# Kernel optimization log

Hardware: AMD Instinct MI355X
Metric: run time of the kernel (lower is better)

## Reference

```python
"""Hybrid decoder layer: parallel head groups (sliding-window GQA with attention sinks || chunkwise retention),
then cross-attention into memory tokens, then a PEER product-key expert FFN, pre-RMSNorm residual trunk.

Inputs:  x (BATCH, SEQ, D_MODEL) f32, mem (BATCH, MEM_LEN, D_MODEL) f32, positions (BATCH, SEQ) int32,
         plus per-layer parameters stacked along a leading DEPTH axis.
Output:  (BATCH, SEQ, D_MODEL) final-RMSNorm-ed residual stream.
"""
import jax, jax.numpy as jnp
from jax import lax

D_MODEL = 2048
BATCH = 8
SEQ = 2048
DEPTH = 1

MEM_LEN = 256
EPS = 1e-6
GN_EPS = 1e-5
ROPE_THETA = 10000.0
HEAD_DIM = 64
ATT_Q_HEADS = 16
ATT_KV_HEADS = 2
ATT_WIDTH = ATT_Q_HEADS * HEAD_DIM
WINDOW = 128
BLOCK = 128
RET_HEADS = 4
RET_HEAD_DIM = 256
RET_WIDTH = RET_HEADS * RET_HEAD_DIM
RET_CHUNK = 128
MIX_WIDTH = ATT_WIDTH + RET_WIDTH
ATT_KV_WIDTH = ATT_KV_HEADS * HEAD_DIM
IN_COLS = ATT_WIDTH + 2 * ATT_KV_WIDTH + 4 * RET_WIDTH
XATT_HEADS = 4
XATT_HEAD_DIM = 128
XATT_WIDTH = XATT_HEADS * XATT_HEAD_DIM
PEER_HEADS = 8
PEER_N_KEYS = 128
PEER_N_EXPERTS = PEER_N_KEYS * PEER_N_KEYS
PEER_QUERY_DIM = 256
PEER_HALF_DIM = PEER_QUERY_DIM // 2
PEER_TOPK = 16
PEER_TOKEN_BLOCK = 128


def rmsnorm(x, g):
    xf = x.astype(jnp.float32)
    y = xf * lax.rsqrt(jnp.mean(xf * xf, axis=-1, keepdims=True) + EPS)
    return (y * g.astype(jnp.float32)).astype(x.dtype)


def rope(x, positions):
    dh = x.shape[-1]
    inv_freq = ROPE_THETA ** (-jnp.arange(0, dh, 2, dtype=jnp.float32) / dh)
    ang = positions.astype(jnp.float32)[..., None] * inv_freq
    cos = jnp.cos(ang)[:, :, None, :]
    sin = jnp.sin(ang)[:, :, None, :]
    xf = x.astype(jnp.float32)
    x1, x2 = xf[..., : dh // 2], xf[..., dh // 2:]
    out = jnp.concatenate([x1 * cos - x2 * sin, x2 * cos + x1 * sin], axis=-1)
    return out.astype(x.dtype)


def sliding_window_attention(q, k, v, sinks):
    B, S = q.shape[0], q.shape[1]
    nb = S // BLOCK
    G = ATT_Q_HEADS // ATT_KV_HEADS
    qb = q.reshape(B, nb, BLOCK, ATT_KV_HEADS, G, HEAD_DIM)
    kb = k.reshape(B, nb, BLOCK, ATT_KV_HEADS, HEAD_DIM)
    vb = v.reshape(B, nb, BLOCK, ATT_KV_HEADS, HEAD_DIM)
    pad = ((0, 0), (1, 0), (0, 0), (0, 0), (0, 0))
    kk = jnp.concatenate([jnp.pad(kb, pad)[:, :-1], kb], axis=2)
    vv = jnp.concatenate([jnp.pad(vb, pad)[:, :-1], vb], axis=2)
    scores = jnp.einsum('bnqhgd,bnkhd->bnhgqk', qb, kk).astype(jnp.float32) * (HEAD_DIM ** -0.5)
    qi = jnp.arange(BLOCK)[:, None] + BLOCK
    ki = jnp.arange(2 * BLOCK)[None, :]
    band = (qi - ki >= 0) & (qi - ki < WINDOW)
    blk = jnp.arange(nb)[:, None, None]
    valid = band[None] & ((blk > 0) | (ki[None] >= BLOCK))
    scores = jnp.where(valid[None, :, None, None], scores, -jnp.inf)
    sink = sinks.astype(jnp.float32).reshape(ATT_KV_HEADS, G)[None, None, :, :, None, None]
    sink = jnp.broadcast_to(sink, scores.shape[:-1] + (1,))
    probs = jax.nn.softmax(jnp.concatenate([scores, sink], axis=-1), axis=-1)[..., :-1]
    out = jnp.einsum('bnhgqk,bnkhd->bnqhgd', probs.astype(v.dtype), vv)
    return out.reshape(B, S, ATT_Q_HEADS, HEAD_DIM)


def retention(q, k, v):
    B, S = q.shape[0], q.shape[1]
    C = RET_CHUNK
    nc = S // C
    qc = q.astype(jnp.float32).reshape(B, nc, C, RET_HEADS, RET_HEAD_DIM)
    kc = k.astype(jnp.float32).reshape(B, nc, C, RET_HEADS, RET_HEAD_DIM) * (RET_HEAD_DIM ** -0.5)
    vc = v.astype(jnp.float32).reshape(B, nc, C, RET_HEADS, RET_HEAD_DIM)
    log_gamma = jnp.log1p(-jnp.exp2(-5.0 - jnp.arange(RET_HEADS, dtype=jnp.float32)))
    idx = jnp.arange(C, dtype=jnp.float32)
    diff = idx[:, None] - idx[None, :]
    decay = jnp.where(diff[None] >= 0, jnp.exp(jnp.maximum(diff, 0.0)[None] * log_gamma[:, None, None]), 0.0)
    inner = jnp.einsum('bnihd,bnjhd->bnhij', qc, kc) * decay[None, None]
    inner_out = jnp.einsum('bnhij,bnjhe->bnihe', inner, vc)
    zeta = jnp.exp((C - 1 - idx)[None, :] * log_gamma[:, None])
    xi = jnp.exp((idx + 1)[None, :] * log_gamma[:, None])
    kv = jnp.einsum('bnjhd,hj,bnjhe->bnhde', kc, zeta, vc)
    chunk_decay = jnp.exp(C * log_gamma)[None, :, None, None]

    def step(state, kv_n):
        return state * chunk_decay + kv_n, state

    init = jnp.zeros((B, RET_HEADS, RET_HEAD_DIM, RET_HEAD_DIM), jnp.float32)
    _, states = lax.scan(step, init, jnp.moveaxis(kv, 1, 0))
    states = jnp.moveaxis(states, 0, 1)
    cross = jnp.einsum('bnihd,hi,bnhde->bnihe', qc, xi, states)
    return (inner_out + cross).reshape(B, S, RET_HEADS, RET_HEAD_DIM)


def hybrid_mixer(xn, positions, w_in, sinks, att_gain, ret_gain, w_out):
    B, S, _ = xn.shape
    dt = xn.dtype
    h = xn @ w_in
    splits = [ATT_WIDTH, ATT_WIDTH + ATT_KV_WIDTH, ATT_WIDTH + 2 * ATT_KV_WIDTH]
    base = ATT_WIDTH + 2 * ATT_KV_WIDTH
    splits += [base + RET_WIDTH, base + 2 * RET_WIDTH, base + 3 * RET_WIDTH]
    qa, ka, va, qr, kr, vr, gr = jnp.split(h, splits, axis=-1)
    qa = rope(qa.reshape(B, S, ATT_Q_HEADS, HEAD_DIM), positions)
    ka = rope(ka.reshape(B, S, ATT_KV_HEADS, HEAD_DIM), positions)
    va = va.reshape(B, S, ATT_KV_HEADS, HEAD_DIM)
    oa = sliding_window_attention(qa, ka, va, sinks).astype(jnp.float32)
    oa = oa * lax.rsqrt(jnp.mean(oa * oa, axis=-1, keepdims=True) + EPS)
    oa = oa.reshape(B, S, ATT_WIDTH) * att_gain.astype(jnp.float32)
    qr = rope(qr.reshape(B, S, RET_HEADS, RET_HEAD_DIM), positions)
    kr = rope(kr.reshape(B, S, RET_HEADS, RET_HEAD_DIM), positions)
    vr = vr.reshape(B, S, RET_HEADS, RET_HEAD_DIM)
    orr = retention(qr, kr, vr)
    mu = jnp.mean(orr, axis=-1, keepdims=True)
    var = jnp.mean(jnp.square(orr - mu), axis=-1, keepdims=True)
    orr = ((orr - mu) * lax.rsqrt(var + GN_EPS)).reshape(B, S, RET_WIDTH) * ret_gain.astype(jnp.float32)
    orr = orr * jax.nn.silu(gr.astype(jnp.float32))
    y = jnp.concatenate([oa, orr], axis=-1).astype(dt)
    return y @ w_out


def memory_cross_attention(xn, memn, w_xq, w_xk, w_xv, w_xo):
    B, S, _ = xn.shape
    M = memn.shape[1]
    q = (xn @ w_xq).reshape(B, S, XATT_HEADS, XATT_HEAD_DIM)
    k = (memn @ w_xk).reshape(B, M, XATT_HEADS, XATT_HEAD_DIM)
    v = (memn @ w_xv).reshape(B, M, XATT_HEADS, XATT_HEAD_DIM)
    s = jnp.einsum('bshd,bmhd->bhsm', q, k).astype(jnp.float32) * (XATT_HEAD_DIM ** -0.5)
    p = jax.nn.softmax(s, axis=-1).astype(v.dtype)
    o = jnp.einsum('bhsm,bmhd->bshd', p, v).reshape(B, S, XATT_WIDTH)
    return o @ w_xo


def peer_ffn(xn, w_pq, sub_keys, expert_u, expert_v):
    B, S, D = xn.shape
    T = B * S
    xt = xn.reshape(T, D)
    q = (xt @ w_pq).reshape(T, PEER_HEADS, 2, PEER_HALF_DIM)
    s = jnp.einsum('thpd,hpkd->thpk', q, sub_keys).astype(jnp.float32)
    s1, i1 = lax.top_k(s[:, :, 0], PEER_TOPK)
    s2, i2 = lax.top_k(s[:, :, 1], PEER_TOPK)
    cand_s = (s1[..., :, None] + s2[..., None, :]).reshape(T, PEER_HEADS, PEER_TOPK * PEER_TOPK)
    cand_i = (i1[..., :, None] * PEER_N_KEYS + i2[..., None, :]).reshape(T, PEER_HEADS, PEER_TOPK * PEER_TOPK)
    top_s, top_pos = lax.top_k(cand_s, PEER_TOPK)
    experts = jnp.take_along_axis(cand_i, top_pos, axis=-1)
    gates = jax.nn.softmax(top_s, axis=-1).astype(xn.dtype)
    nblk = T // PEER_TOKEN_BLOCK
    hk = PEER_HEADS * PEER_TOPK

    def block(args):
        xb, eb, gb = args
        u = jnp.take(expert_u, eb, axis=0)
        act = jax.nn.gelu(jnp.einsum('tkd,td->tk', u, xb), approximate=False)
        v = jnp.take(expert_v, eb, axis=0)
        return jnp.einsum('tk,tkd->td', gb * act, v)

    y = lax.map(block, (xt.reshape(nblk, PEER_TOKEN_BLOCK, D),
                        experts.reshape(nblk, PEER_TOKEN_BLOCK, hk),
                        gates.reshape(nblk, PEER_TOKEN_BLOCK, hk)))
    return y.reshape(B, S, D)


def setup_inputs(seed: int = 0) -> dict:
    key = jax.random.key(seed)
    ks = jax.random.split(key, 24)
    nrm = jax.random.normal
    f32 = jnp.float32

    def gain(k, n):
        return 1.0 + 0.02 * nrm(k, (DEPTH, n), f32)

    x = nrm(ks[0], (BATCH, SEQ, D_MODEL), f32)
    mem = nrm(ks[1], (BATCH, MEM_LEN, D_MODEL), f32)
    offsets = jax.random.randint(ks[2], (BATCH, 1), 0, 4096, dtype=jnp.int32)
    positions = offsets + jnp.arange(SEQ, dtype=jnp.int32)[None, :]
    return {
        "x": x,
        "mem": mem,
        "positions": positions,
        "mix_norm_gain": gain(ks[3], D_MODEL),
        "w_in": nrm(ks[4], (DEPTH, D_MODEL, IN_COLS), f32) * D_MODEL ** -0.5,
        "att_sinks": nrm(ks[5], (DEPTH, ATT_Q_HEADS), f32),
        "att_out_gain": gain(ks[6], ATT_WIDTH),
        "ret_out_gain": gain(ks[7], RET_WIDTH),
        "w_out": nrm(ks[8], (DEPTH, MIX_WIDTH, D_MODEL), f32) * MIX_WIDTH ** -0.5,
        "cross_norm_gain": gain(ks[9], D_MODEL),
        "mem_norm_gain": gain(ks[10], D_MODEL),
        "w_xq": nrm(ks[11], (DEPTH, D_MODEL, XATT_WIDTH), f32) * D_MODEL ** -0.5,
        "w_xk": nrm(ks[12], (DEPTH, D_MODEL, XATT_WIDTH), f32) * D_MODEL ** -0.5,
        "w_xv": nrm(ks[13], (DEPTH, D_MODEL, XATT_WIDTH), f32) * D_MODEL ** -0.5,
        "w_xo": nrm(ks[14], (DEPTH, XATT_WIDTH, D_MODEL), f32) * XATT_WIDTH ** -0.5,
        "ffn_norm_gain": gain(ks[15], D_MODEL),
        "w_peer_q": nrm(ks[16], (DEPTH, D_MODEL, PEER_HEADS * PEER_QUERY_DIM), f32) * D_MODEL ** -0.5,
        "peer_sub_keys": nrm(ks[17], (DEPTH, PEER_HEADS, 2, PEER_N_KEYS, PEER_HALF_DIM), f32) * PEER_HALF_DIM ** -0.5,
        "peer_u": nrm(ks[18], (DEPTH, PEER_N_EXPERTS, D_MODEL), f32) * D_MODEL ** -0.5,
        "peer_v": nrm(ks[19], (DEPTH, PEER_N_EXPERTS, D_MODEL), f32) * (PEER_HEADS * PEER_TOPK) ** -0.5,
        "final_norm_gain": 1.0 + 0.02 * nrm(ks[20], (D_MODEL,), f32),
    }


def reference(x, mem, positions, mix_norm_gain, w_in, att_sinks, att_out_gain, ret_out_gain, w_out,
              cross_norm_gain, mem_norm_gain, w_xq, w_xk, w_xv, w_xo, ffn_norm_gain,
              w_peer_q, peer_sub_keys, peer_u, peer_v, final_norm_gain):
    for l in range(DEPTH):
        x = x + hybrid_mixer(rmsnorm(x, mix_norm_gain[l]), positions, w_in[l], att_sinks[l],
                             att_out_gain[l], ret_out_gain[l], w_out[l])
        x = x + memory_cross_attention(rmsnorm(x, cross_norm_gain[l]), rmsnorm(mem, mem_norm_gain[l]),
                                       w_xq[l], w_xk[l], w_xv[l], w_xo[l])
        x = x + peer_ffn(rmsnorm(x, ffn_norm_gain[l]), w_peer_q[l], peer_sub_keys[l], peer_u[l], peer_v[l])
    return rmsnorm(x, final_norm_gain)
```

## Files before the change

kernel.hip:

```cpp
#include <hip/hip_runtime.h>
#include <cstdio>
#include <cstdint>
#include <cmath>
#ifndef WGM_P1
#define WGM_P1 4
#endif
#ifndef WGM_P3
#define WGM_P3 4
#endif
#ifndef WGM_P4
#define WGM_P4 4
#endif
#ifndef WGM_P6
#define WGM_P6 4
#endif
#ifndef WGM_P7
#define WGM_P7 4
#endif
namespace pg8 {
#define PG8_LAS __attribute__((address_space(3)))
typedef unsigned short bf16_t;
typedef short bf16x8 __attribute__((ext_vector_type(8)));
typedef float f32x4 __attribute__((ext_vector_type(4)));
typedef unsigned u32x4 __attribute__((ext_vector_type(4)));
// ... 142 lines not shown
constexpr float C2Q = 0.125f * LOG2E;
constexpr float C3Q = 0.08838834764831845f * LOG2E;
constexpr size_t MiB = 1u << 20;
constexpr size_t WS_CTL = 0, CTL_ZERO_BYTES = 64 * 1024;
constexpr size_t WS_WIN = 2 * MiB, WS_WOUT = 23 * MiB, WS_WXQ = 31 * MiB, WS_WXKV = 33 * MiB, WS_WXO = 37 * MiB, WS_WPQ = 39 * MiB;
constexpr size_t WS_XB = 48 * MiB, WS_MEMB = 112 * MiB;
constexpr size_t WS_COSA = 120 * MiB, WS_SINA = 122 * MiB, WS_COSR = 124 * MiB, WS_SINR = 132 * MiB;
constexpr size_t WS_SS0 = 140 * MiB, WS_SS1 = WS_SS0 + 65536, WS_SS2 = WS_SS1 + 65536, WS_SSM = WS_SS2 + 65536;
constexpr size_t WS_KX = 141 * MiB, WS_VX = 143 * MiB, WS_QX = 145 * MiB, WS_OX = 161 * MiB, WS_EXP = 177 * MiB, WS_GATE = 185 * MiB;
constexpr size_t WS_Y = 193 * MiB;
constexpr size_t WS_QA = 257 * MiB, WS_KA = 289 * MiB, WS_VA = 293 * MiB, WS_QR = 297 * MiB, WS_KR = 329 * MiB, WS_VR = 361 * MiB, WS_GR = 393 * MiB;
constexpr size_t WS_UB = 425 * MiB, WS_VB = 457 * MiB, WS_SU = 489 * MiB, WS_SV = WS_SU + 65536;
constexpr size_t WS_END = 490 * MiB;

#define GAS __attribute__((address_space(1)))
#define LAS __attribute__((address_space(3)))
typedef unsigned short bf16_t;
typedef short bf16x8 __attribute__((ext_vector_type(8)));
typedef short v4i16 __attribute__((ext_vector_type(4)));
typedef float f32x4 __attribute__((ext_vector_type(4)));
typedef float f32x2 __attribute__((ext_vector_type(2)));
typedef unsigned u32x4 __attribute__((ext_vector_type(4)));
typedef unsigned u32x2 __attribute__((ext_vector_type(2)));
typedef __bf16 bf16x2_t __attribute__((ext_vector_type(2)));

__device__ __forceinline__ unsigned pk2(float lo, float hi) { f32x2 v = {lo, hi}; bf16x2_t b = __builtin_convertvector(v, bf16x2_t); return __builtin_bit_cast(unsigned, b); }
__device__ __forceinline__ float bf_lo(unsigned w) { return __uint_as_float(w << 16); }
__device__ __forceinline__ float bf_hi(unsigned w) { return __uint_as_float(w & 0xffff0000u); }
__device__ __forceinline__ float wave_sum(float v) {
#pragma unroll
    for (int o = 1; o < 64; o <<= 1) v += __shfl_xor(v, o);
    return v;
}

struct EpiP1 {
    static constexpr bool PERM = true;
    unsigned char* ws;
    __device__ __forceinline__ void operator()(const pg8::f32x4 (&acc)[2][2][4][2], const pg8::Unit& u, int wr, int wc, int fr, int fq) const {
        if (u.kind == 1) {
            const float* ssm = (const float*)(ws + WS_SSM);
            bf16_t* O = (bf16_t*)(ws + ((u.pn < 2) ? WS_KX : WS_VX)); const int cb = (u.pn & 1) * 256 + wc * 32 + 8 * fq;
#pragma unroll
            for (int ai = 0; ai < 2; ++ai)
#pragma unroll
                for (int m = 0; m < 4; ++m) { const int row = u.pm * 256 + ai * 128 + wr * 64 + m * 16 + fr; const float rs = rsqrtf(ssm[row] * (1.f / DM) + EPS);
#pragma unroll
                    for (int bj = 0; bj < 2; ++bj) { const f32x4 v0 = acc[ai][bj][m][0] * rs, v1 = acc[ai][bj][m][1] * rs;
                        u32x4 w; w.x = pk2(v0[0], v0[1]); w.y = pk2(v0[2], v0[3]); w.z = pk2(v1[0], v1[1]); w.w = pk2(v1[2], v1[3]);
                        *(u32x4*)(O + (size_t)row * 512 + cb + bj * 128) = w; } }
            return;
        }
        const float* ss0 = (const float*)(ws + WS_SS0);
        const int pn = u.pn;
        size_t ooff, ctoff, stoff; int pitch, colbase, i0, half, tw; float sc; bool rope;
        if (pn < 4)        { ooff = WS_QA; pitch = 1024; colbase = (4 * pn + wc) * 64; i0 = 8 * fq; half = 32; tw = 32; ctoff = WS_COSA; stoff = WS_SINA; sc = C2Q; rope = true; }
        else if (pn == 4)  { if (wc < 2) { ooff = WS_KA; colbase = wc * 64; rope = true; } else { ooff = WS_VA; colbase = (wc - 2) * 64; rope = false; }
                             pitch = 128; i0 = 8 * fq; half = 32; tw = 32; ctoff = WS_COSA; stoff = WS_SINA; sc = 1.f; }
        else { const int q = (pn - 5) >> 2, h = (pn - 5) & 3; ooff = WS_QR + (size_t)q * (32 * MiB); pitch = 1024; colbase = h * 256; i0 = 32 * wc + 8 * fq; half = 128; tw = 128; ctoff = WS_COSR; stoff = WS_SINR;
               sc = (q == 1) ? 0.0625f : 1.f; rope = (q < 2); }
        bf16_t* O = (bf16_t*)(ws + ooff); const float* ct = (const float*)(ws + ctoff); const float* st = (const float*)(ws + stoff);
#pragma unroll
        for (int ai = 0; ai < 2; ++ai)
#pragma unroll
            for (int m = 0; m < 4; ++m) { const int row = u.pm * 256 + ai * 128 + wr * 64 + m * 16 + fr; const float rs = rsqrtf(ss0[row] * (1.f / DM) + EPS) * sc;
                f32x4 a0 = acc[ai][0][m][0] * rs, a1 = acc[ai][0][m][1] * rs, b0 = acc[ai][1][m][0] * rs, b1 = acc[ai][1][m][1] * rs;
                if (rope) { const f32x4 c0 = *(const f32x4*)(ct + (size_t)row * tw + i0), c1 = *(const f32x4*)(ct + (size_t)row * tw + i0 + 4);
                            const f32x4 s0 = *(const f32x4*)(st + (size_t)row * tw + i0), s1 = *(const f32x4*)(st + (size_t)row * tw + i0 + 4);
                            const f32x4 o0 = a0 * c0 - b0 * s0, o1 = a1 * c1 - b1 * s1, p0 = b0 * c0 + a0 * s0, p1 = b1 * c1 + a1 * s1; a0 = o0; a1 = o1; b0 = p0; b1 = p1; }
                bf16_t* rp = O + (size_t)row * pitch + colbase + i0;
                u32x4 w; w.x = pk2(a0[0], a0[1]); w.y = pk2(a0[2], a0[3]); w.z = pk2(a1[0], a1[1]); w.w = pk2(a1[2], a1[3]); *(u32x4*)rp = w;
                w.x = pk2(b0[0], b0[1]); w.y = pk2(b0[2], b0[3]); w.z = pk2(b1[0], b1[1]); w.w = pk2(b1[2], b1[3]); *(u32x4*)(rp + half) = w; }
    }
};
struct EpiRes1 {
    static constexpr bool PERM = true;
    bf16_t* XB; float* ss;
    __device__ __forceinline__ void operator()(const pg8::f32x4 (&acc)[2][2][4][2], const pg8::Unit& u, int wr, int wc, int fr, int fq) const {
        const int col0 = u.pn * 256 + wc * 32 + 8 * fq;
#pragma unroll
        for (int ai = 0; ai < 2; ++ai) {
            u32x4 r[4][2];
#pragma unroll
            for (int m = 0; m < 4; ++m) { const size_t off = (size_t)(u.pm * 256 + ai * 128 + wr * 64 + m * 16 + fr) * DM + col0;
#pragma unroll
                for (int bj = 0; bj < 2; ++bj) r[m][bj] = *(const u32x4*)(XB + off + bj * 128); }
#pragma unroll
            for (int m = 0; m < 4; ++m) { const int row = u.pm * 256 + ai * 128 + wr * 64 + m * 16 + fr; const size_t off = (size_t)row * DM + col0; float s = 0.f;
#pragma unroll
                for (int bj = 0; bj < 2; ++bj) { const size_t o = off + bj * 128;
                    const u32x4 q = r[m][bj];
                    const f32x4 v0 = (f32x4){bf_lo(q.x), bf_hi(q.x), bf_lo(q.y), bf_hi(q.y)} + acc[ai][bj][m][0], v1 = (f32x4){bf_lo(q.z), bf_hi(q.z), bf_lo(q.w), bf_hi(q.w)} + acc[ai][bj][m][1];
                    u32x4 w; w.x = pk2(v0[0], v0[1]); w.y = pk2(v0[2], v0[3]); w.z = pk2(v1[0], v1[1]); w.w = pk2(v1[2], v1[3]); *(u32x4*)(XB + o) = w;
                    s += ((v0[0] * v0[0] + v0[1] * v0[1]) + (v0[2] * v0[2] + v0[3] * v0[3])) + ((v1[0] * v1[0] + v1[1] * v1[1]) + (v1[2] * v1[2] + v1[3] * v1[3])); }
                s += __shfl_xor(s, 16); s += __shfl_xor(s, 32);
                if (fq == 0) atomicAdd(ss + row, s); }
            asm volatile("" ::: "memory");
        }
    }
};
struct EpiRes2 {
    static constexpr bool PERM = true;
    bf16_t* XB; float* ss;
    __device__ __forceinline__ void operator()(const pg8::f32x4 (&acc)[2][2][4][2], const pg8::Unit& u, int wr, int wc, int fr, int fq) const {
        const int col0 = u.pn * 256 + wc * 32 + 8 * fq;
        u32x4 r[2][4][2];
#pragma unroll
        for (int ai = 0; ai < 2; ++ai)
#pragma unroll
            for (int m = 0; m < 4; ++m) { const size_t off = (size_t)(u.pm * 256 + ai * 128 + wr * 64 + m * 16 + fr) * DM + col0;
#pragma unroll
                for (int bj = 0; bj < 2; ++bj) r[ai][m][bj] = *(const u32x4*)(XB + off + bj * 128); }
#pragma unroll
        for (int ai = 0; ai < 2; ++ai)
#pragma unroll
            for (int m = 0; m < 4; ++m) { const int row = u.pm * 256 + ai * 128 + wr * 64 + m * 16 + fr; const size_t off = (size_t)row * DM + col0; float s = 0.f;
#pragma unroll
                for (int bj = 0; bj < 2; ++bj) { const size_t o = off + bj * 128; const u32x4 q = r[ai][m][bj];
// ... 143 lines not shown
__device__ __forceinline__ void swa_unit(LAS unsigned char* lds, int b, int n, int kvh, const bf16_t* QA, const bf16_t* KA, const bf16_t* VA,
                                         const float* sinks, const float* att_gain, bf16_t* Y) {
    constexpr int KS = 144;
    const int tid = threadIdx.x, lane = tid & 63, c = lane & 15, g = lane >> 4; const int w = __builtin_amdgcn_readfirstlane(tid >> 6);
    LAS unsigned char* Kl = lds; LAS unsigned char* Vl = lds + 256 * KS;
    for (int i = tid; i < 2048; i += 512) { const int key = i >> 3, ch = i & 7, pos = 128 * (n - 1) + key; u32x4 kv = {0u, 0u, 0u, 0u}, vv = {0u, 0u, 0u, 0u};
        if (pos >= 0) { const size_t off = (size_t)(b * SEQ + pos) * 128 + kvh * 64 + ch * 8; kv = *(const u32x4*)(KA + off); vv = *(const u32x4*)(VA + off); }
        *(LAS u32x4*)(Kl + key * KS + ch * 16) = kv; *(LAS u32x4*)(Vl + key * KS + ch * 16) = vv; }
    __syncthreads();
    const int hq = kvh * 8 + w; const float sink = sinks[hq] * LOG2E;
    bf16x8 qn[2];
#pragma unroll
    for (int ks = 0; ks < 2; ++ks) qn[ks] = *(const bf16x8*)(QA + (size_t)(b * SEQ + 128 * n + c) * 1024 + hq * 64 + ks * 32 + 8 * g);
    for (int a = 0; a < 8; ++a) {
        const int t = b * SEQ + 128 * n + 16 * a + c; const int kb0 = (a & ~1) * 16; const int qi = 128 + 16 * a + c;
        bf16x8 qf[2];
#pragma unroll
        for (int ks = 0; ks < 2; ++ks) { qf[ks] = qn[ks]; qn[ks] = *(const bf16x8*)(QA + (size_t)(t + (a < 7 ? 16 : 0)) * 1024 + hq * 64 + ks * 32 + 8 * g); }
        f32x4 s[10]; float m = sink;
#pragma unroll
        for (int blk = 0; blk < 10; ++blk) { const int key0 = kb0 + 16 * blk; f32x4 acc = {0.f, 0.f, 0.f, 0.f};
#pragma unroll
            for (int ks = 0; ks < 2; ++ks) { const bf16x8 kf = *(LAS const bf16x8*)(Kl + (key0 + c) * KS + (ks * 32 + 8 * g) * 2); acc = MFMA16(kf, qf[ks], acc); }
#pragma unroll
            for (int r = 0; r < 4; ++r) { const int j = key0 + 4 * g + r; const bool ok = (j <= qi) && (j > qi - 128) && (n > 0 || j >= 128);
                acc[r] = ok ? acc[r] : -INFINITY; m = fmaxf(m, acc[r]); }
            s[blk] = acc; }
        m = fmaxf(m, __shfl_xor(m, 16)); m = fmaxf(m, __shfl_xor(m, 32));
        float l = 0.f;
#pragma unroll
        for (int blk = 0; blk < 10; ++blk)
#pragma unroll
            for (int r = 0; r < 4; ++r) { const float p = __builtin_amdgcn_exp2f(s[blk][r] - m); s[blk][r] = p; l += p; }
        l += __shfl_xor(l, 16); l += __shfl_xor(l, 32); l += __builtin_amdgcn_exp2f(sink - m);
        f32x4 o[4];
#pragma unroll
        for (int db = 0; db < 4; ++db) o[db] = (f32x4){0.f, 0.f, 0.f, 0.f};
#pragma unroll
        for (int kp = 0; kp < 5; ++kp) { const bf16x8 pf = pack_p(s[2 * kp], s[2 * kp + 1]); const int key0 = kb0 + 32 * kp;
#pragma unroll
            for (int db = 0; db < 4; ++db) { const bf16x8 af = vt_frag(Vl + (key0 + 4 * g + (c >> 2)) * KS + (16 * db + 4 * (c & 3)) * 2, 16 * KS); o[db] = MFMA16(af, pf, o[db]); } }
        const float inv = 1.f / l; float q2 = 0.f;
#pragma unroll
        for (int db = 0; db < 4; ++db) { o[db] = o[db] * inv; q2 += (o[db][0] * o[db][0] + o[db][1] * o[db][1]) + (o[db][2] * o[db][2] + o[db][3] * o[db][3]); }
        q2 += __shfl_xor(q2, 16); q2 += __shfl_xor(q2, 32);
        const float rms = rsqrtf(q2 * (1.f / 64.f) + EPS);
#pragma unroll
        for (int db = 0; db < 4; ++db) { const int col = hq * 64 + 16 * db + 4 * g; const f32x4 gn = *(const f32x4*)(att_gain + col); const f32x4 v = o[db] * rms * gn;
            u32x2 wv; wv.x = pk2(v[0], v[1]); wv.y = pk2(v[2], v[3]); *(u32x2*)(Y + (size_t)t * DM + col) = wv; }
    }
    __syncthreads();
}

__device__ __forceinline__ void ret_unit(LAS unsigned char* lds, int b, int h, int qb, const bf16_t* QR, const bf16_t* KR, const bf16_t* VR, const bf16_t* GR,
                                         const float* ret_gain, bf16_t* Y) {
    constexpr int RS = 544, TB = 64 * RS;
    const int tid = threadIdx.x, lane = tid & 63, c = lane & 15, g = lane >> 4; const int w = __builtin_amdgcn_readfirstlane(tid >> 6);
    const int nt = 2 * qb + 2; const size_t rowb = (size_t)b * SEQ; const int hoff = h * 256;
    const int qpos = 128 * qb + 16 * w + c; const size_t t = rowb + qpos;
    const float lg = log2f(1.f - exp2f(-5.f - (float)h));
    bf16x8 qf[8];
#pragma unroll
    for (int ks = 0; ks < 8; ++ks) qf[ks] = *(const bf16x8*)(QR + t * 1024 + hoff + ks * 32 + 8 * g);
    f32x4 o[16];
#pragma unroll
    for (int db = 0; db < 16; ++db) o[db] = (f32x4){0.f, 0.f, 0.f, 0.f};
    u32x4 pk[4], pv[4];
#define RET_LOAD(kt) do { _Pragma("unroll") for (int i = 0; i < 4; ++i) { const int id = tid + 512 * i, key = id >> 5, ch = id & 31; const size_t off = (rowb + 64 * (kt) + key) * 1024 + hoff + ch * 8; \
        pk[i] = *(const u32x4*)(KR + off); pv[i] = *(const u32x4*)(VR + off); } } while (0)
#define RET_WRITE(buf) do { _Pragma("unroll") for (int i = 0; i < 4; ++i) { const int id = tid + 512 * i, key = id >> 5, ch = id & 31; \
        *(LAS u32x4*)(lds + (buf) * 2 * TB + key * RS + ch * 16) = pk[i]; *(LAS u32x4*)(lds + (buf) * 2 * TB + TB + key * RS + ch * 16) = pv[i]; } } while (0)
    RET_LOAD(0); RET_WRITE(0); __syncthreads();
    for (int kt = 0; kt < nt; ++kt) {
        const int buf = kt & 1;
        if (kt + 1 < nt) RET_LOAD(kt + 1);
        if (64 * kt <= 128 * qb + 16 * w + 15) {
            LAS const unsigned char* Kl = lds + buf * 2 * TB; LAS const unsigned char* Vl = Kl + TB;
            f32x4 s[4];
#pragma unroll
            for (int blk = 0; blk < 4; ++blk) { f32x4 acc = {0.f, 0.f, 0.f, 0.f};
#pragma unroll
                for (int ks = 0; ks < 8; ++ks) { const bf16x8 kf = *(LAS const bf16x8*)(Kl + (16 * blk + c) * RS + (ks * 32 + 8 * g) * 2); acc = MFMA16(kf, qf[ks], acc); }
#pragma unroll
                for (int r = 0; r < 4; ++r) { const int d = qpos - (64 * kt + 16 * blk + 4 * g + r); const float dec = __builtin_amdgcn_exp2f((float)d * lg); acc[r] = (d >= 0) ? acc[r] * dec : 0.f; }
                s[blk] = acc; }
#pragma unroll
            for (int kp = 0; kp < 2; ++kp) { const bf16x8 pf = pack_p(s[2 * kp], s[2 * kp + 1]);
#pragma unroll
                for (int db = 0; db < 16; ++db) { const bf16x8 af = vt_frag(Vl + (32 * kp + 4 * g + (c >> 2)) * RS + (16 * db + 4 * (c & 3)) * 2, 16 * RS); o[db] = MFMA16(af, pf, o[db]); }
                __builtin_amdgcn_sched_barrier(0); }
        }
        if (kt + 1 < nt) RET_WRITE(buf ^ 1);
        __syncthreads();
    }
#undef RET_LOAD
#undef RET_WRITE
    float s1 = 0.f;
#pragma unroll
    for (int db = 0; db < 16; ++db) s1 += (o[db][0] + o[db][1]) + (o[db][2] + o[db][3]);
    s1 += __shfl_xor(s1, 16); s1 += __shfl_xor(s1, 32);
    const float mu = s1 * (1.f / 256.f); float s2 = 0.f;
#pragma unroll
    for (int db = 0; db < 16; ++db) { o[db] = o[db] - mu; s2 += (o[db][0] * o[db][0] + o[db][1] * o[db][1]) + (o[db][2] * o[db][2] + o[db][3] * o[db][3]); }
    s2 += __shfl_xor(s2, 16); s2 += __shfl_xor(s2, 32);
    const float rstd = rsqrtf(s2 * (1.f / 256.f) + GN_EPS);
#pragma unroll
    for (int db = 0; db < 16; ++db) { const int col = hoff + 16 * db + 4 * g; const f32x4 gn = *(const f32x4*)(ret_gain + col); const u32x2 gw = *(const u32x2*)(GR + t * 1024 + col);
        const float z0 = bf_lo(gw.x), z1 = bf_hi(gw.x), z2 = bf_lo(gw.y), z3 = bf_hi(gw.y);
        f32x4 v = o[db] * rstd * gn;
        v[0] *= z0 / (1.f + __expf(-z0)); v[1] *= z1 / (1.f + __expf(-z1)); v[2] *= z2 / (1.f + __expf(-z2)); v[3] *= z3 / (1.f + __expf(-z3));
        u32x2 wv; wv.x = pk2(v[0], v[1]); wv.y = pk2(v[2], v[3]); *(u32x2*)(Y + t * DM + 1024 + col) = wv; }
}

__device__ __forceinline__ void xattn_unit(LAS unsigned char* lds, int b, int hx, int qblk, const bf16_t* QX, const bf16_t* KX, const bf16_t* VX, bf16_t* OX) {
    constexpr int KS = 288;
    const int tid = threadIdx.x, lane = tid & 63, c = lane & 15, g = lane >> 4; const int w = __builtin_amdgcn_readfirstlane(tid >> 6);
    LAS unsigned char* Kl = lds; LAS unsigned char* Vl = lds + 256 * KS;
    for (int i = tid; i < 4096; i += 512) { const int key = i >> 4, ch = i & 15; const size_t off = (size_t)(b * MEML + key) * 512 + hx * 128 + ch * 8;
        *(LAS u32x4*)(Kl + key * KS + ch * 16) = *(const u32x4*)(KX + off); *(LAS u32x4*)(Vl + key * KS + ch * 16) = *(const u32x4*)(VX + off); }
    __syncthreads();
    bf16x8 qn[4];
#pragma unroll
    for (int ks = 0; ks < 4; ++ks) qn[ks] = *(const bf16x8*)(QX + ((size_t)b * SEQ + 256 * qblk + 16 * w + c) * 512 + hx * 128 + ks * 32 + 8 * g);
#pragma unroll 1
    for (int pass = 0; pass < 2; ++pass) {
        const size_t t = (size_t)b * SEQ + 256 * qblk + 128 * pass + 16 * w + c;
        bf16x8 qf[4];
#pragma unroll
        for (int ks = 0; ks < 4; ++ks) { qf[ks] = qn[ks]; qn[ks] = *(const bf16x8*)(QX + (t + (pass == 0 ? 128 : 0)) * 512 + hx * 128 + ks * 32 + 8 * g); }
        f32x4 s[16]; float m = -INFINITY;
#pragma unroll
        for (int blk = 0; blk < 16; ++blk) { f32x4 acc = {0.f, 0.f, 0.f, 0.f};
#pragma unroll
            for (int ks = 0; ks < 4; ++ks) { const bf16x8 kf = *(LAS const bf16x8*)(Kl + (16 * blk + c) * KS + (ks * 32 + 8 * g) * 2); acc = MFMA16(kf, qf[ks], acc); }
            m = fmaxf(fmaxf(fmaxf(acc[0], acc[1]), fmaxf(acc[2], acc[3])), m); s[blk] = acc; __builtin_amdgcn_sched_barrier(0); }
        m = fmaxf(m, __shfl_xor(m, 16)); m = fmaxf(m, __shfl_xor(m, 32));
        float l = 0.f;
#pragma unroll
        for (int blk = 0; blk < 16; ++blk)
#pragma unroll
            for (int r = 0; r < 4; ++r) { const float p = __builtin_amdgcn_exp2f(s[blk][r] - m); s[blk][r] = p; l += p; }
        l += __shfl_xor(l, 16); l += __shfl_xor(l, 32);
        f32x4 o[8];
#pragma unroll
        for (int db = 0; db < 8; ++db) o[db] = (f32x4){0.f, 0.f, 0.f, 0.f};
#pragma unroll
        for (int kp = 0; kp < 8; ++kp) { const bf16x8 pf = pack_p(s[2 * kp], s[2 * kp + 1]);
#pragma unroll
            for (int db = 0; db < 8; ++db) { const bf16x8 af = vt_frag(Vl + (32 * kp + 4 * g + (c >> 2)) * KS + (16 * db + 4 * (c & 3)) * 2, 16 * KS); o[db] = MFMA16(af, pf, o[db]); }
// ... 396 lines not shown
#define PHASE_ON(k) true
#endif
#define IN(k) (lo <= (k) && (k) < hi)
#ifdef REPEAT_PHASE
#define REP(k) for (int _rep = 0; _rep < (((k) == REPEAT_PHASE) ? 2 : 1); ++_rep)
#else
#define REP(k)
#endif
#define SEAM(k) do { if (IN(k) && IN((k) + 1)) xcd_barrier(bar); } while (0)
    const int gw = vcu * NWAVES + wave, NGW = G * NWAVES;

    REP(0) if (PHASE_ON(0) && IN(0)) {
        LAS float* scr = (LAS float*)(lds + wave * 8448);
        constexpr int I_IN = 32 * (IN_COLS / 32), I_XQ = 32 * 16;
        constexpr int NITEMS = I_IN + 2 * I_XQ;
        for (int it = gw; it < NITEMS; it += NGW) {
            int r = it;
            if (r < I_IN) { p0_transpose_item<true>(IN_w_in, IN_g_mix, DM, IN_COLS, WIN, 0, scr, r, lane); continue; } r -= I_IN;
            if (r < I_XQ) { p0_transpose_item<false>(IN_w_xk, IN_g_mem, DM, 512, WXKV, 0, scr, r, lane); continue; } r -= I_XQ;
            p0_transpose_item<false>(IN_w_xv, IN_g_mem, DM, 512, WXKV, 512, scr, r, lane);
        }
        for (int m = gw; m < T_TOK; m += 2 * NGW) row2_to_bf16(IN_x + (size_t)m * DM, XB + (size_t)m * DM, SS0 + m, (size_t)NGW, lane);
        for (int m = gw; m < MT; m += NGW) row_to_bf16(IN_mem + (size_t)m * DM, MEMB + (size_t)m * DM, SSM + m, lane);
        const int gt = vcu * (NWAVES * 64) + tid, NGT = G * NWAVES * 64;
        for (int i = gt; i < T_TOK * 128; i += NGT) { const int tok = i >> 7, f = i & 127; const float ang = (float)IN_positions[tok] * args.inv_freq[f]; float cc, sn; sincos_red(ang, cc, sn);
            COSR[i] = cc; SINR[i] = sn; }
        for (int i = gt; i < T_TOK * 32; i += NGT) { const int tok = i >> 5, f = i & 31; const float ang = (float)IN_positions[tok] * args.inv_freq[4 * f]; float cc, sn; sincos_red(ang, cc, sn);
            COSA[i] = cc; SINA[i] = sn; }
        for (int i = gt; i < T_TOK; i += NGT) { SS1[i] = 0.f; SS2[i] = 0.f; }
        __syncthreads();
    }
    SEAM(0);
    REP(1) if (PHASE_ON(1) && IN(1)) {
        pg8::Sched S; S.A = (const char*)XB; S.B = (const char*)WIN; S.nM = T_TOK / 256; S.nN = IN_COLS / 256; S.nwg = S.nM * S.nN;
        S.A2 = (const char*)MEMB; S.B2 = (const char*)WXKV; S.nM2 = MT / 256; S.nwg2 = (MT / 256) * 4; S.G = G; S.c = bx; S.WGM = WGM_P1; S.tstep = (size_t)256 * DM * 2;
        EpiP1 E{ws};
        pg8::gemm_phase<EpiP1>(lds, DM, S, E);
        unsigned* qctr = (unsigned*)(ws + WS_CTL) + 8192 + 64; volatile LAS unsigned* qw = (volatile LAS unsigned*)(lds + MISC_OFF) + 16;
        LAS float* scr = (LAS float*)(lds + wave * 8448);
        for (;;) {
            if (tid == 0) qw[0] = atomicAdd(qctr, 1u);
            __syncthreads(); const unsigned chunk = qw[0]; __syncthreads();
            if (chunk >= 640u + NF1) break;
            if (chunk < 640u) { int r = (int)chunk * 8 + wave;
                if (r < 2048) p0_transpose_item<false>(IN_w_out, nullptr, DM, DM, WOUT, 0, scr, r, lane);
                else if ((r -= 2048) < 512) p0_transpose_item<false>(IN_w_xq, IN_g_cross, DM, 512, WXQ, 0, scr, r, lane);
                else if ((r -= 512) < 512) p0_transpose_item<false>(IN_w_xo, nullptr, 512, DM, WXO, 0, scr, r, lane);
                else p0_transpose_item<false>(IN_w_pq, IN_g_ffn, DM, DM, WPQ, 0, scr, r - 512, lane);
            } else fp8_chunk((int)chunk - 640, wave, lane, IN_peer_u, IN_peer_v, IN_g_ffn, UB, VB, SU, SV);
        }
    }
    SEAM(1);
    REP(2) if (PHASE_ON(2) && IN(2)) {
#ifdef PROBE_RET_X
        for (int rr = 0; rr < PROBE_RET_X; ++rr)
#endif
        for (int u = vcu; u < 256; u += G) { const int bh = u >> 3, s = u & 7; ret_unit(lds, bh >> 2, bh & 3, s, QR, KR, VR, GR, IN_ret_gain, Y); ret_unit(lds, bh >> 2, bh & 3, 15 - s, QR, KR, VR, GR, IN_ret_gain, Y); }
#ifdef PROBE_SWA_X
        for (int rr = 0; rr < PROBE_SWA_X; ++rr)
#endif
        for (int u = vcu; u < 256; u += G) swa_unit(lds, u >> 5, (u >> 1) & 15, u & 1, QA, KA, VA, IN_sinks, IN_att_gain, Y);
    }
    SEAM(2);
    if (PHASE_ON(3) && IN(3)) {
        pg8::Sched S; S.A = (const char*)Y; S.B = (const char*)WOUT; S.WGM = WGM_P3; S.nM = T_TOK / 256; S.nN = DM / 256; S.nwg = S.nM * S.nN; S.A2 = nullptr; S.B2 = nullptr; S.nM2 = 1; S.nwg2 = 0; S.G = G; S.c = bx; S.tstep = (size_t)256 * DM * 2;
        EpiRes1 E{XB, SS1};
        pg8::gemm_phase<EpiRes1, false>(lds, DM, S, E);
    }
    SEAM(3);
    REP(4) if (PHASE_ON(4) && IN(4)) {
        pg8::Sched S; S.A = (const char*)XB; S.B = (const char*)WXQ; S.WGM = WGM_P4; S.nM = T_TOK / 256; S.nN = 2; S.nwg = S.nM * S.nN; S.A2 = nullptr; S.B2 = nullptr; S.nM2 = 1; S.nwg2 = 0; S.G = G; S.c = bx; S.tstep = (size_t)256 * DM * 2;
        EpiScale E{QX, 512, SS1, C3Q};
        pg8::gemm_phase<EpiScale>(lds, DM, S, E);
        unsigned* qctr = (unsigned*)(ws + WS_CTL) + 8192; volatile LAS unsigned* qw = (volatile LAS unsigned*)(lds + MISC_OFF) + 16;
        for (;;) {
            if (tid == 0) qw[0] = atomicAdd(qctr, 1u);
            __syncthreads(); const unsigned chunk = qw[0] + NF1; __syncthreads();
            if (chunk >= 2048u) break;
            fp8_chunk((int)chunk, wave, lane, IN_peer_u, IN_peer_v, IN_g_ffn, UB, VB, SU, SV);
        }
    }
    SEAM(4);
    REP(5) if (PHASE_ON(5) && IN(5)) { for (int u = vcu; u < 256; u += G) xattn_unit(lds, u >> 5, (u >> 3) & 3, u & 7, QX, KX, VX, OX); }
    SEAM(5);
    if (PHASE_ON(6) && IN(6)) {
        pg8::Sched S; S.A = (const char*)OX; S.B = (const char*)WXO; S.WGM = WGM_P6; S.nM = T_TOK / 256; S.nN = DM / 256; S.nwg = S.nM * S.nN; S.A2 = nullptr; S.B2 = nullptr; S.nM2 = 1; S.nwg2 = 0; S.G = G; S.c = bx; S.tstep = (size_t)256 * 512 * 2;
        EpiRes2 E{XB, SS2};
        pg8::gemm_phase<EpiRes2, false>(lds, 512, S, E);
    }
    SEAM(6);
    REP(7) if (PHASE_ON(7) && IN(7)) {
        pg8::Sched S; S.A = (const char*)XB; S.B = (const char*)WPQ; S.WGM = WGM_P7; S.nM = T_TOK / 256; S.nN = DM / 256; S.nwg = S.nM * S.nN; S.A2 = nullptr; S.B2 = nullptr; S.nM2 = 1; S.nwg2 = 0; S.G = G; S.c = bx; S.tstep = (size_t)256 * DM * 2;
        EpiScale E{PQ, DM, SS2, 1.f};
        pg8::gemm_phase<EpiScale>(lds, DM, S, E);
        asm volatile("s_waitcnt vmcnt(0)" ::: "memory"); __syncthreads();
        { pg8::Unit u; for (int i = 0; S.next(i, u); ++i) peer_topk_unit(lds, u.pm, u.pn, PQ, IN_subk, EXPI, GATE); }
    }
    SEAM(7);
    if (PHASE_ON(9) && IN(9)) {
        LAS float* gl = (LAS float*)(lds + 98304);
        for (int i = tid; i < DM; i += NWAVES * 64) { gl[i] = IN_g_ffn[i]; gl[DM + i] = IN_g_fin[i]; }
        __syncthreads();
        if (gw < T_TOK) peer_gather_wave(lds + wave * 12288, gl, gw, NGW, XB, UB, VB, SU, SV, EXPI, GATE, IN_out, lane);
    }
#undef IN
#undef SEAM
}

extern "C" void kernel_launch(void* const* d_in, const int* in_sizes, int n_in, void* d_out, int out_size, void* d_ws, size_t ws_size, hipStream_t stream) {
    static int grid = 0;
    if (grid == 0) {
        if (n_in != 21 || out_size != T_TOK * DM || ws_size < WS_END) { fprintf(stderr, "kernel_launch: unexpected problem (n_in %d out %d ws %zu)\n", n_in, out_size, ws_size); grid = -1; return; }
        int dev = 0, cus = 0;
        if (hipGetDevice(&dev) != hipSuccess || hipDeviceGetAttribute(&cus, hipDeviceAttributeMultiprocessorCount, dev) != hipSuccess) { grid = -1; return; }
        if (hipFuncSetAttribute((const void*)fwd_kernel, hipFuncAttributeMaxDynamicSharedMemorySize, LDS_BYTES) != hipSuccess) { fprintf(stderr, "kernel_launch: hipFuncSetAttribute failed\n"); grid = -1; return; }
        (void)hipGetLastError();
        grid = cus;
    }
    if (grid < 0) return;
    (void)hipMemsetAsync((char*)d_ws + WS_CTL, 0, CTL_ZERO_BYTES, stream);
    Args a{};
    for (int i = 0; i < 21; ++i) a.in[i] = d_in[i];
    a.out = (float*)d_out; a.ws = (unsigned char*)d_ws;
    for (int i = 0; i < 128; ++i) a.inv_freq[i] = (float)pow(10000.0, -(double)(2 * i) / 256.0);
#ifdef MK_PER_PHASE
    for (int p = 0; p < N_PHASES; ++p) { a.ph_lo = p; a.ph_hi = p + 1;
#ifdef REPEAT_LAUNCH
        if (p == REPEAT_LAUNCH) for (int r = 0; r < 4; ++r) hipLaunchKernelGGL(fwd_kernel, dim3(grid), dim3(NWAVES * 64), LDS_BYTES, stream, a);
#endif
        hipLaunchKernelGGL(fwd_kernel, dim3(grid), dim3(NWAVES * 64), LDS_BYTES, stream, a); }
#else
    a.ph_lo = 0; a.ph_hi = N_PHASES; hipLaunchKernelGGL(fwd_kernel, dim3(grid), dim3(NWAVES * 64), LDS_BYTES, stream, a);
#endif
}
```

Measured before the change: 1.737 ms.

## Replace quadratic retention with chunkwise state recurrence across two phases

Retention moves from a quadratic per-query-block scan over all prior keys to the chunkwise form. A new phase computes a decayed K^T V state per 128-token chunk into workspace, and a following phase combines each chunk's intra-chunk attention with the previous chunk state. The per-position decay is folded into the K epilogue scale and a per-query output scale, so the inner-loop exp2 disappears. This cuts retention work from quadratic to linear in sequence length, at the cost of an extra grid-wide phase barrier, workspace traffic for the states, and bf16 rounding of the stored states.

```diff
diff --git a/kernel.hip b/kernel.hip
--- a/kernel.hip
+++ b/kernel.hip
@@ -218,17 +218,17 @@
         }
         const float* ss0 = (const float*)(ws + WS_SS0);
         const int pn = u.pn;
-        size_t ooff, ctoff, stoff; int pitch, colbase, i0, half, tw; float sc; bool rope;
+        size_t ooff, ctoff, stoff; int pitch, colbase, i0, half, tw; float sc, zl = 0.f; bool rope;
         if (pn < 4)        { ooff = WS_QA; pitch = 1024; colbase = (4 * pn + wc) * 64; i0 = 8 * fq; half = 32; tw = 32; ctoff = WS_COSA; stoff = WS_SINA; sc = C2Q; rope = true; }
         else if (pn == 4)  { if (wc < 2) { ooff = WS_KA; colbase = wc * 64; rope = true; } else { ooff = WS_VA; colbase = (wc - 2) * 64; rope = false; }
                              pitch = 128; i0 = 8 * fq; half = 32; tw = 32; ctoff = WS_COSA; stoff = WS_SINA; sc = 1.f; }
         else { const int q = (pn - 5) >> 2, h = (pn - 5) & 3; ooff = WS_QR + (size_t)q * (32 * MiB); pitch = 1024; colbase = h * 256; i0 = 32 * wc + 8 * fq; half = 128; tw = 128; ctoff = WS_COSR; stoff = WS_SINR;
-               sc = (q == 1) ? 0.0625f : 1.f; rope = (q < 2); }
+               sc = (q == 1) ? 0.0625f : 1.f; rope = (q < 2); if (q == 1) zl = log2f(1.f - exp2f(-5.f - (float)h)); }
         bf16_t* O = (bf16_t*)(ws + ooff); const float* ct = (const float*)(ws + ctoff); const float* st = (const float*)(ws + stoff);
 #pragma unroll
         for (int ai = 0; ai < 2; ++ai)
 #pragma unroll
-            for (int m = 0; m < 4; ++m) { const int row = u.pm * 256 + ai * 128 + wr * 64 + m * 16 + fr; const float rs = rsqrtf(ss0[row] * (1.f / DM) + EPS) * sc;
+            for (int m = 0; m < 4; ++m) { const int row = u.pm * 256 + ai * 128 + wr * 64 + m * 16 + fr; const float rs = rsqrtf(ss0[row] * (1.f / DM) + EPS) * sc * __builtin_amdgcn_exp2f((float)(127 - (row & 127)) * zl);
                 f32x4 a0 = acc[ai][0][m][0] * rs, a1 = acc[ai][0][m][1] * rs, b0 = acc[ai][1][m][0] * rs, b1 = acc[ai][1][m][1] * rs;
                 if (rope) { const f32x4 c0 = *(const f32x4*)(ct + (size_t)row * tw + i0), c1 = *(const f32x4*)(ct + (size_t)row * tw + i0 + 4);
                             const f32x4 s0 = *(const f32x4*)(st + (size_t)row * tw + i0), s1 = *(const f32x4*)(st + (size_t)row * tw + i0 + 4);
@@ -478,12 +478,58 @@
     __syncthreads();
 }
 
-__device__ __forceinline__ void ret_unit(LAS unsigned char* lds, int b, int h, int qb, const bf16_t* QR, const bf16_t* KR, const bf16_t* VR, const bf16_t* GR,
-                                         const float* ret_gain, bf16_t* Y) {
+__device__ __forceinline__ bf16_t* ret_state_base(unsigned char* ws, int bh) {
+    return (bf16_t*)(ws + ((bh < 25) ? WS_QX + (size_t)bh * 1966080 : WS_MEMB + (size_t)(bh - 25) * 1966080));
+}
+__device__ __forceinline__ void ret_state_unit(LAS unsigned char* lds, int bh, int dr, const bf16_t* KR, const bf16_t* VR, bf16_t* ST) {
+    constexpr int RS = 544, TB = 64 * RS, KSS = 80, BUFB = 2 * TB + 128 * KSS;
+    int tid_ = threadIdx.x; asm volatile("" : "+v"(tid_));
+    const int tid = tid_, lane = tid & 63, c = lane & 15, g = lane >> 4; const int w = __builtin_amdgcn_readfirstlane(tid >> 6);
+    const int b = bh >> 2, h = bh & 3; const size_t rowb = (size_t)b * SEQ; const int hoff = h * 256;
+    const float g128 = exp2f(128.f * log2f(1.f - exp2f(-5.f - (float)h)));
+    u32x4 vA[8], kA, vB[8], kB;
+#define ST_LOAD(V, K, m) do { const int m_ = ((m) < 15) ? (m) : 14; _Pragma("unroll") for (int i = 0; i < 8; ++i) { const int id = tid + 512 * i, key = id >> 5, ch = id & 31; \
+            V[i] = *(const u32x4*)(VR + (rowb + 128 * m_ + key) * 1024 + hoff + ch * 8); } \
+        K = *(const u32x4*)(KR + (rowb + 128 * m_ + (tid >> 2)) * 1024 + hoff + 32 * dr + (tid & 3) * 8); } while (0)
+#define ST_WRITE(V, K, buf) do { LAS unsigned char* B_ = lds + (buf) * BUFB; _Pragma("unroll") for (int i = 0; i < 8; ++i) { const int id = tid + 512 * i, key = id >> 5, ch = id & 31; \
+            *(LAS u32x4*)(B_ + (key >> 6) * TB + (key & 63) * RS + ch * 16) = V[i]; } \
+        *(LAS u32x4*)(B_ + 2 * TB + (tid >> 2) * KSS + (tid & 3) * 16) = K; } while (0)
+    f32x4 acc[2][2];
+#pragma unroll
+    for (int i = 0; i < 2; ++i)
+#pragma unroll
+        for (int j = 0; j < 2; ++j) acc[i][j] = (f32x4){0.f, 0.f, 0.f, 0.f};
+#define ST_COMPUTE(m, buf) do { LAS const unsigned char* B_ = lds + (buf) * BUFB; \
+        _Pragma("unroll") for (int kp = 0; kp < 4; ++kp) { bf16x8 af[2], bfr[2]; \
+            _Pragma("unroll") for (int rb = 0; rb < 2; ++rb) af[rb] = vt_frag(B_ + 2 * TB + (32 * kp + 4 * g + (c >> 2)) * KSS + (16 * rb + 4 * (c & 3)) * 2, 16 * KSS); \
+            _Pragma("unroll") for (int j = 0; j < 2; ++j) bfr[j] = vt_frag(B_ + (kp >> 1) * TB + (32 * (kp & 1) + 4 * g + (c >> 2)) * RS + (16 * (2 * w + j) + 4 * (c & 3)) * 2, 16 * RS); \
+            _Pragma("unroll") for (int rb = 0; rb < 2; ++rb) _Pragma("unroll") for (int j = 0; j < 2; ++j) acc[rb][j] = MFMA16(af[rb], bfr[j], acc[rb][j]); } \
+        _Pragma("unroll") for (int rb = 0; rb < 2; ++rb) _Pragma("unroll") for (int j = 0; j < 2; ++j) { acc[rb][j] = acc[rb][j] * g128; \
+            u32x2 o_; o_.x = pk2(acc[rb][j][0], acc[rb][j][1]); o_.y = pk2(acc[rb][j][2], acc[rb][j][3]); \
+            *(u32x2*)(ST + (size_t)(m) * 65536 + (16 * (2 * w + j) + c) * 256 + 32 * dr + 16 * rb + 4 * g) = o_; } } while (0)
+    ST_LOAD(vA, kA, 0); ST_LOAD(vB, kB, 1);
+    ST_WRITE(vA, kA, 0); ST_LOAD(vA, kA, 2);
+    __syncthreads();
+#pragma unroll 1
+    for (int m = 0; m < 15; m += 2) {
+        ST_COMPUTE(m, 0);
+        ST_WRITE(vB, kB, 1); ST_LOAD(vB, kB, m + 3);
+        __syncthreads();
+        if (m + 1 < 15) ST_COMPUTE(m + 1, 1);
+        ST_WRITE(vA, kA, 0); ST_LOAD(vA, kA, m + 4);
+        __syncthreads();
+    }
+#undef ST_LOAD
+#undef ST_WRITE
+#undef ST_COMPUTE
+}
+__device__ __forceinline__ void ret_chunk_unit(LAS unsigned char* lds, int b, int h, int n, const bf16_t* QR, const bf16_t* KR, const bf16_t* VR, const bf16_t* GR, const bf16_t* ST,
+                                               const float* ret_gain, bf16_t* Y) {
     constexpr int RS = 544, TB = 64 * RS;
-    const int tid = threadIdx.x, lane = tid & 63, c = lane & 15, g = lane >> 4; const int w = __builtin_amdgcn_readfirstlane(tid >> 6);
-    const int nt = 2 * qb + 2; const size_t rowb = (size_t)b * SEQ; const int hoff = h * 256;
-    const int qpos = 128 * qb + 16 * w + c; const size_t t = rowb + qpos;
+    int tid_ = threadIdx.x; asm volatile("" : "+v"(tid_));
+    const int tid = tid_, lane = tid & 63, c = lane & 15, g = lane >> 4; const int w = __builtin_amdgcn_readfirstlane(tid >> 6);
+    const size_t rowb = (size_t)b * SEQ; const int hoff = h * 256;
+    const int ql = 16 * w + c; const size_t t = rowb + 128 * n + ql;
     const float lg = log2f(1.f - exp2f(-5.f - (float)h));
     bf16x8 qf[8];
 #pragma unroll
@@ -492,35 +538,53 @@
 #pragma unroll
     for (int db = 0; db < 16; ++db) o[db] = (f32x4){0.f, 0.f, 0.f, 0.f};
     u32x4 pk[4], pv[4];
-#define RET_LOAD(kt) do { _Pragma("unroll") for (int i = 0; i < 4; ++i) { const int id = tid + 512 * i, key = id >> 5, ch = id & 31; const size_t off = (rowb + 64 * (kt) + key) * 1024 + hoff + ch * 8; \
-        pk[i] = *(const u32x4*)(KR + off); pv[i] = *(const u32x4*)(VR + off); } } while (0)
-#define RET_WRITE(buf) do { _Pragma("unroll") for (int i = 0; i < 4; ++i) { const int id = tid + 512 * i, key = id >> 5, ch = id & 31; \
-        *(LAS u32x4*)(lds + (buf) * 2 * TB + key * RS + ch * 16) = pk[i]; *(LAS u32x4*)(lds + (buf) * 2 * TB + TB + key * RS + ch * 16) = pv[i]; } } while (0)
-    RET_LOAD(0); RET_WRITE(0); __syncthreads();
-    for (int kt = 0; kt < nt; ++kt) {
-        const int buf = kt & 1;
-        if (kt + 1 < nt) RET_LOAD(kt + 1);
-        if (64 * kt <= 128 * qb + 16 * w + 15) {
+    const bf16_t* Sn = ST + (size_t)(n > 0 ? n - 1 : 0) * 65536;
+#define RC_LOAD(st) do { int tl = tid; asm volatile("" : "+v"(tl)); if ((st) < 4) { _Pragma("unroll") for (int i = 0; i < 4; ++i) { const int id = tl + 512 * i; pk[i] = *(const u32x4*)(Sn + (size_t)(st) * 16384 + id * 8); } } \
+        else { _Pragma("unroll") for (int i = 0; i < 4; ++i) { const int id = tl + 512 * i, key = id >> 5, ch = id & 31; const size_t off = (rowb + 128 * n + 64 * ((st) - 4) + key) * 1024 + hoff + ch * 8; \
+            pk[i] = *(const u32x4*)(KR + off); pv[i] = *(const u32x4*)(VR + off); } } } while (0)
+#define RC_WRITE(buf, st) do { int tl = tid; asm volatile("" : "+v"(tl)); _Pragma("unroll") for (int i = 0; i < 4; ++i) { const int id = tl + 512 * i, key = id >> 5, ch = id & 31; \
+        *(LAS u32x4*)(lds + (buf) * 2 * TB + key * RS + ch * 16) = pk[i]; if ((st) >= 4) *(LAS u32x4*)(lds + (buf) * 2 * TB + TB + key * RS + ch * 16) = pv[i]; } } while (0)
+    const int st0 = (n > 0) ? 0 : 4;
+    if (n > 0) { RC_LOAD(0); RC_WRITE(0, 0); } else { RC_LOAD(4); RC_WRITE(0, 4); }
+    __syncthreads();
+#pragma unroll
+    for (int st = 0; st < 6; ++st) {
+        if (st >= st0) {
+            const int buf = st & 1;
             LAS const unsigned char* Kl = lds + buf * 2 * TB; LAS const unsigned char* Vl = Kl + TB;
-            f32x4 s[4];
-#pragma unroll
-            for (int blk = 0; blk < 4; ++blk) { f32x4 acc = {0.f, 0.f, 0.f, 0.f};
-#pragma unroll
-                for (int ks = 0; ks < 8; ++ks) { const bf16x8 kf = *(LAS const bf16x8*)(Kl + (16 * blk + c) * RS + (ks * 32 + 8 * g) * 2); acc = MFMA16(kf, qf[ks], acc); }
-#pragma unroll
-                for (int r = 0; r < 4; ++r) { const int d = qpos - (64 * kt + 16 * blk + 4 * g + r); const float dec = __builtin_amdgcn_exp2f((float)d * lg); acc[r] = (d >= 0) ? acc[r] * dec : 0.f; }
-                s[blk] = acc; }
-#pragma unroll
-            for (int kp = 0; kp < 2; ++kp) { const bf16x8 pf = pack_p(s[2 * kp], s[2 * kp + 1]);
-#pragma unroll
-                for (int db = 0; db < 16; ++db) { const bf16x8 af = vt_frag(Vl + (32 * kp + 4 * g + (c >> 2)) * RS + (16 * db + 4 * (c & 3)) * 2, 16 * RS); o[db] = MFMA16(af, pf, o[db]); }
-                __builtin_amdgcn_sched_barrier(0); }
+            if (st + 1 < 6) RC_LOAD(st + 1);
+            if (st < 4) {
+#pragma unroll
+                for (int blk = 0; blk < 4; ++blk) { f32x4 acc = {0.f, 0.f, 0.f, 0.f};
+#pragma unroll
+                    for (int ks = 0; ks < 8; ++ks) { const bf16x8 kf = *(LAS const bf16x8*)(Kl + (16 * blk + c) * RS + (ks * 32 + 8 * g) * 2); acc = MFMA16(kf, qf[ks], acc); }
+                    o[(st < 4 ? 4 * st : 0) + blk] = acc; }
+                __builtin_amdgcn_sched_barrier(0);
+            } else if (64 * (st - 4) <= 16 * w + 15) {
+                f32x4 s[4];
+#pragma unroll
+                for (int blk = 0; blk < 4; ++blk) { f32x4 acc = {0.f, 0.f, 0.f, 0.f};
+#pragma unroll
+                    for (int ks = 0; ks < 8; ++ks) { const bf16x8 kf = *(LAS const bf16x8*)(Kl + (16 * blk + c) * RS + (ks * 32 + 8 * g) * 2); acc = MFMA16(kf, qf[ks], acc); }
+#pragma unroll
+                    for (int r = 0; r < 4; ++r) { const int d = ql - (64 * (st - 4) + 16 * blk + 4 * g + r); acc[r] = (d >= 0) ? acc[r] : 0.f; }
+                    s[blk] = acc; }
+#pragma unroll
+                for (int kp = 0; kp < 2; ++kp) { const bf16x8 pf = pack_p(s[2 * kp], s[2 * kp + 1]);
+#pragma unroll
+                    for (int db = 0; db < 16; ++db) { const bf16x8 af = vt_frag(Vl + (32 * kp + 4 * g + (c >> 2)) * RS + (16 * db + 4 * (c & 3)) * 2, 16 * RS); o[db] = MFMA16(af, pf, o[db]); }
+                    __builtin_amdgcn_sched_barrier(0); }
+            }
+            if (st + 1 < 6) RC_WRITE(buf ^ 1, st + 1);
+            __syncthreads();
+            __builtin_amdgcn_sched_barrier(0);
         }
-        if (kt + 1 < nt) RET_WRITE(buf ^ 1);
-        __syncthreads();
-    }
-#undef RET_LOAD
-#undef RET_WRITE
+    }
+#undef RC_LOAD
+#undef RC_WRITE
+    { const float qs = __builtin_amdgcn_exp2f((float)(ql - 127) * lg);
+#pragma unroll
+      for (int db = 0; db < 16; ++db) o[db] = o[db] * qs; }
     float s1 = 0.f;
 #pragma unroll
     for (int db = 0; db < 16; ++db) s1 += (o[db][0] + o[db][1]) + (o[db][2] + o[db][3]);
@@ -1023,23 +1087,21 @@
     }
     SEAM(1);
     REP(2) if (PHASE_ON(2) && IN(2)) {
-#ifdef PROBE_RET_X
-        for (int rr = 0; rr < PROBE_RET_X; ++rr)
-#endif
-        for (int u = vcu; u < 256; u += G) { const int bh = u >> 3, s = u & 7; ret_unit(lds, bh >> 2, bh & 3, s, QR, KR, VR, GR, IN_ret_gain, Y); ret_unit(lds, bh >> 2, bh & 3, 15 - s, QR, KR, VR, GR, IN_ret_gain, Y); }
-#ifdef PROBE_SWA_X
-        for (int rr = 0; rr < PROBE_SWA_X; ++rr)
-#endif
+        for (int u = vcu; u < 256; u += G) ret_state_unit(lds, u >> 3, u & 7, KR, VR, ret_state_base(ws, u >> 3));
         for (int u = vcu; u < 256; u += G) swa_unit(lds, u >> 5, (u >> 1) & 15, u & 1, QA, KA, VA, IN_sinks, IN_att_gain, Y);
     }
     SEAM(2);
-    if (PHASE_ON(3) && IN(3)) {
+    REP(3) if (PHASE_ON(3) && IN(3)) {
+        for (int u = vcu; u < 512; u += G) { const int bh = u >> 4, n = u & 15; ret_chunk_unit(lds, bh >> 2, bh & 3, n, QR, KR, VR, GR, ret_state_base(ws, bh), IN_ret_gain, Y); }
+    }
+    SEAM(3);
+    if (PHASE_ON(4) && IN(4)) {
         pg8::Sched S; S.A = (const char*)Y; S.B = (const char*)WOUT; S.WGM = WGM_P3; S.nM = T_TOK / 256; S.nN = DM / 256; S.nwg = S.nM * S.nN; S.A2 = nullptr; S.B2 = nullptr; S.nM2 = 1; S.nwg2 = 0; S.G = G; S.c = bx; S.tstep = (size_t)256 * DM * 2;
         EpiRes1 E{XB, SS1};
         pg8::gemm_phase<EpiRes1, false>(lds, DM, S, E);
     }
-    SEAM(3);
-    REP(4) if (PHASE_ON(4) && IN(4)) {
+    SEAM(4);
+    REP(5) if (PHASE_ON(5) && IN(5)) {
         pg8::Sched S; S.A = (const char*)XB; S.B = (const char*)WXQ; S.WGM = WGM_P4; S.nM = T_TOK / 256; S.nN = 2; S.nwg = S.nM * S.nN; S.A2 = nullptr; S.B2 = nullptr; S.nM2 = 1; S.nwg2 = 0; S.G = G; S.c = bx; S.tstep = (size_t)256 * DM * 2;
         EpiScale E{QX, 512, SS1, C3Q};
         pg8::gemm_phase<EpiScale>(lds, DM, S, E);
@@ -1051,23 +1113,23 @@
             fp8_chunk((int)chunk, wave, lane, IN_peer_u, IN_peer_v, IN_g_ffn, UB, VB, SU, SV);
         }
     }
-    SEAM(4);
-    REP(5) if (PHASE_ON(5) && IN(5)) { for (int u = vcu; u < 256; u += G) xattn_unit(lds, u >> 5, (u >> 3) & 3, u & 7, QX, KX, VX, OX); }
     SEAM(5);
-    if (PHASE_ON(6) && IN(6)) {
+    REP(6) if (PHASE_ON(6) && IN(6)) { for (int u = vcu; u < 256; u += G) xattn_unit(lds, u >> 5, (u >> 3) & 3, u & 7, QX, KX, VX, OX); }
+    SEAM(6);
+    if (PHASE_ON(7) && IN(7)) {
         pg8::Sched S; S.A = (const char*)OX; S.B = (const char*)WXO; S.WGM = WGM_P6; S.nM = T_TOK / 256; S.nN = DM / 256; S.nwg = S.nM * S.nN; S.A2 = nullptr; S.B2 = nullptr; S.nM2 = 1; S.nwg2 = 0; S.G = G; S.c = bx; S.tstep = (size_t)256 * 512 * 2;
         EpiRes2 E{XB, SS2};
         pg8::gemm_phase<EpiRes2, false>(lds, 512, S, E);
     }
-    SEAM(6);
-    REP(7) if (PHASE_ON(7) && IN(7)) {
+    SEAM(7);
+    REP(8) if (PHASE_ON(8) && IN(8)) {
         pg8::Sched S; S.A = (const char*)XB; S.B = (const char*)WPQ; S.WGM = WGM_P7; S.nM = T_TOK / 256; S.nN = DM / 256; S.nwg = S.nM * S.nN; S.A2 = nullptr; S.B2 = nullptr; S.nM2 = 1; S.nwg2 = 0; S.G = G; S.c = bx; S.tstep = (size_t)256 * DM * 2;
         EpiScale E{PQ, DM, SS2, 1.f};
         pg8::gemm_phase<EpiScale>(lds, DM, S, E);
         asm volatile("s_waitcnt vmcnt(0)" ::: "memory"); __syncthreads();
         { pg8::Unit u; for (int i = 0; S.next(i, u); ++i) peer_topk_unit(lds, u.pm, u.pn, PQ, IN_subk, EXPI, GATE); }
     }
-    SEAM(7);
+    SEAM(8);
     if (PHASE_ON(9) && IN(9)) {
         LAS float* gl = (LAS float*)(lds + 98304);
         for (int i = tid; i < DM; i += NWAVES * 64) { gl[i] = IN_g_ffn[i]; gl[DM + i] = IN_g_fin[i]; }
```

Result: no change. 1.725 ms (-0.7%).
